# Optimization experiments

Measured on AMD Instinct MI355X. Metric: run time of the kernel, lower is better.

The kernel has to match this reference:

```python
import jax, jax.numpy as jnp
from jax import lax

D_MODEL = 1024
BATCH = 4
SEQ = 8192
DEPTH = 2

RW_HEADS = 8
RW_HEAD_DIM = 64
RW_WIDTH = RW_HEADS * RW_HEAD_DIM
RW_DECAY_RANK = 64
RW_ICLR_RANK = 64
RW_GATE_RANK = 128
RW_COLS = 3 * RW_WIDTH + RW_DECAY_RANK + RW_ICLR_RANK + RW_GATE_RANK
RW_GN_EPS = 64e-5
RET_HEADS = 4
RET_QK_DIM = 64
RET_V_DIM = 128
RET_QK_WIDTH = RET_HEADS * RET_QK_DIM
RET_V_WIDTH = RET_HEADS * RET_V_DIM
RET_COLS = 2 * RET_QK_WIDTH + 2 * RET_V_WIDTH
RET_CHUNK = 128
ROPE_BASE = 10000.0
SG_GROUPS = 4
SG_CHUNK = 128
SG_WIDTH = 512
SG_GROUP_DIM = SG_WIDTH // SG_GROUPS
SG_COLS = 2 * SG_WIDTH
N_BRANCH = 3
BRANCH_WIDTH = 512
GATE_COLS = N_BRANCH * D_MODEL
IN_COLS = RW_COLS + RET_COLS + SG_COLS + GATE_COLS
D_FF = 2816
CONV_WIDTH = 3
EPS = 1e-6


def rmsnorm(x, g):
    xf = x.astype(jnp.float32)
    y = xf * lax.rsqrt(jnp.mean(xf * xf, axis=-1, keepdims=True) + EPS) * g.astype(jnp.float32)
    return y.astype(x.dtype)


def rwkv7_scan(r, w, k, v, kk, a):
    B, S, H, N = r.shape

    def step(state, inp):
        r_t, w_t, k_t, v_t, kk_t, a_t = inp
        sa = jnp.einsum('bhvk,bhk->bhv', state, -kk_t)
        state = (state * w_t[:, :, None, :]
                 + sa[..., None] * (kk_t * a_t)[:, :, None, :]
                 + v_t[..., None] * k_t[:, :, None, :])
        y = jnp.einsum('bhvk,bhk->bhv', state, r_t)
        return state, y

    xs = tuple(jnp.moveaxis(t.astype(jnp.float32), 1, 0) for t in (r, w, k, v, kk, a))
    s0 = jnp.zeros((B, H, N, N), jnp.float32)
    _, ys = lax.scan(step, s0, xs)
    return jnp.moveaxis(ys, 0, 1)


def rwkv7_branch(p, mu, w0, w_up, a0, a_up, g_up, k_k, k_a, r_k, lnx_g, lnx_b):
    B, S, _ = p.shape
    p_prev = jnp.pad(p, ((0, 0), (1, 0), (0, 0)))[:, :S]
    p = p + mu * (p_prev - p)
    cuts = [RW_WIDTH, 2 * RW_WIDTH, 3 * RW_WIDTH, 3 * RW_WIDTH + RW_DECAY_RANK,
            3 * RW_WIDTH + RW_DECAY_RANK + RW_ICLR_RANK]
    r, k, v, wd, ad, gd = jnp.split(p, cuts, axis=-1)
    w = -jax.nn.softplus(-(w0 + jnp.tanh(wd) @ w_up)) - 0.5
    decay = jnp.exp(-jnp.exp(w.astype(jnp.float32)))
    a = jax.nn.sigmoid(a0 + ad @ a_up)
    g = jax.nn.sigmoid(gd) @ g_up
    kk = (k * k_k).astype(jnp.float32)
    k = k * (1.0 + (a - 1.0) * k_a)

    def heads(t):
        return t.reshape(B, S, RW_HEADS, RW_HEAD_DIM)

    r, k, v, decay, a, kk = map(heads, (r, k, v, decay, a, kk))
    kk = kk / jnp.maximum(jnp.sqrt(jnp.sum(kk * kk, axis=-1, keepdims=True)), 1e-12)
    y = rwkv7_scan(r, decay, k, v, kk, a)
    mean = jnp.mean(y, axis=-1, keepdims=True)
    var = jnp.mean(jnp.square(y - mean), axis=-1, keepdims=True)
    y = (y - mean) * lax.rsqrt(var + RW_GN_EPS) * lnx_g + lnx_b
    y = y + jnp.sum(r * k * r_k, axis=-1, keepdims=True) * v
    return (y.reshape(B, S, RW_WIDTH) * g).astype(p.dtype)


def rotary(t, cos, sin):
    t1, t2 = jnp.split(t, 2, axis=-1)
    c = cos[None, :, None, :]
    s = sin[None, :, None, :]
    return jnp.concatenate([t1 * c - t2 * s, t2 * c + t1 * s], axis=-1)


def retention_branch(p, cos, sin):
    B, S, _ = p.shape
    nC = S // RET_CHUNK
    q, k, v, g = jnp.split(p, [RET_QK_WIDTH, 2 * RET_QK_WIDTH, 2 * RET_QK_WIDTH + RET_V_WIDTH], axis=-1)
    q = rotary(q.reshape(B, S, RET_HEADS, RET_QK_DIM), cos, sin)
    k = rotary(k.reshape(B, S, RET_HEADS, RET_QK_DIM), cos, sin) * (RET_QK_DIM ** -0.5)
    v = v.reshape(B, S, RET_HEADS, RET_V_DIM)

    def chunks(t):
        return t.reshape(B, nC, RET_CHUNK, RET_HEADS, t.shape[-1]).transpose(0, 3, 1, 2, 4)

    qc, kc, vc = chunks(q), chunks(k), chunks(v)
    log_gamma = jnp.log(1.0 - 2.0 ** (-5.0 - jnp.arange(RET_HEADS, dtype=jnp.float32)))
    pos = jnp.arange(RET_CHUNK, dtype=jnp.float32)
    diff = pos[:, None] - pos[None, :]
    decay_in = jnp.where(diff[None] >= 0,
                         jnp.exp(jnp.maximum(diff, 0.0)[None] * log_gamma[:, None, None]), 0.0)
    scores = jnp.einsum('bhnid,bhnjd->bhnij', qc, kc) * decay_in[:, None]
    inner = jnp.einsum('bhnij,bhnje->bhnie', scores, vc)
    k_dec = jnp.exp((RET_CHUNK - 1.0 - pos)[None] * log_gamma[:, None])
    kv = jnp.einsum('bhnjd,bhnje,hj->nbhde', kc, vc, k_dec).astype(jnp.float32)
    chunk_decay = jnp.exp(RET_CHUNK * log_gamma)[None, :, None, None]

    def step(R, kv_n):
        return R * chunk_decay + kv_n, R

    _, R_prev = lax.scan(step, jnp.zeros((B, RET_HEADS, RET_QK_DIM, RET_V_DIM), jnp.float32), kv)
    q_dec = jnp.exp((pos + 1.0)[None] * log_gamma[:, None])
    cross = jnp.einsum('bhnid,nbhde,hi->bhnie', qc, R_prev, q_dec)
    y = (inner + cross).transpose(0, 2, 3, 1, 4).reshape(B, S, RET_HEADS, RET_V_DIM)
    y = y * lax.rsqrt(jnp.mean(y * y, axis=-1, keepdims=True) + EPS)
    return (y.reshape(B, S, RET_V_WIDTH) * jax.nn.silu(g)).astype(p.dtype)


def sgu_branch(p, ln_g, ln_b, w_s, b_s):
    B, S, _ = p.shape
    nC = S // SG_CHUNK
    z = jax.nn.gelu(p, approximate=False)
    u, v = jnp.split(z, 2, axis=-1)
    vf = v.astype(jnp.float32)
    mean = jnp.mean(vf, axis=-1, keepdims=True)
    var = jnp.mean(jnp.square(vf - mean), axis=-1, keepdims=True)
    v = ((vf - mean) * lax.rsqrt(var + EPS) * ln_g + ln_b).astype(p.dtype)
    vc = v.reshape(B, nC, SG_CHUNK, SG_GROUPS, SG_GROUP_DIM)
    causal = jnp.tril(jnp.ones((SG_CHUNK, SG_CHUNK), dtype=bool))
    w = jnp.where(causal[None], w_s, 0.0)
    mixed = jnp.einsum('gij,bnjgd->bnigd', w, vc) + b_s.T[:, :, None]
    return u * mixed.reshape(B, S, SG_WIDTH)


def conv_ffn(h, w_up, conv_w, conv_b, w_down):
    S = h.shape[1]
    u = h @ w_up
    up = jnp.pad(u, ((0, 0), (CONV_WIDTH - 1, 0), (0, 0)))
    c = conv_b
    for j in range(CONV_WIDTH):
        c = c + conv_w[j] * up[:, j:j + S]
    gate, val = jnp.split(c, 2, axis=-1)
    return (jax.nn.silu(gate) * val) @ w_down


def _normal(k, shape, scale):
    return scale * jax.random.normal(k, shape, jnp.float32)


def setup_inputs(seed: int = 0) -> dict:
    key = jax.random.key(seed)
    ks = jax.random.split(key, 32)
    L = DEPTH
    f32 = jnp.float32
    return {
        "x": jax.random.normal(ks[0], (BATCH, SEQ, D_MODEL), f32),
        "norm1_g": 1.0 + _normal(ks[1], (L, D_MODEL), 0.05),
        "w_in": _normal(ks[2], (L, D_MODEL, IN_COLS), D_MODEL ** -0.5),
        "rw_mu": jax.random.uniform(ks[3], (L, RW_COLS), f32),
        "rw_w0": jax.random.uniform(ks[4], (L, RW_WIDTH), f32, -6.0, 1.0),
        "rw_w_up": _normal(ks[5], (L, RW_DECAY_RANK, RW_WIDTH), 0.1 * RW_DECAY_RANK ** -0.5),
        "rw_a0": _normal(ks[6], (L, RW_WIDTH), 0.1),
        "rw_a_up": _normal(ks[7], (L, RW_ICLR_RANK, RW_WIDTH), 0.3 * RW_ICLR_RANK ** -0.5),
        "rw_g_up": _normal(ks[8], (L, RW_GATE_RANK, RW_WIDTH), RW_GATE_RANK ** -0.5),
        "rw_k_k": 0.85 + _normal(ks[9], (L, RW_WIDTH), 0.05),
        "rw_k_a": 1.0 + _normal(ks[10], (L, RW_WIDTH), 0.05),
        "rw_r_k": _normal(ks[11], (L, RW_HEADS, RW_HEAD_DIM), 0.1),
        "rw_lnx_g": 1.0 + _normal(ks[12], (L, RW_HEADS, RW_HEAD_DIM), 0.05),
        "rw_lnx_b": _normal(ks[13], (L, RW_HEADS, RW_HEAD_DIM), 0.02),
        "sg_ln_g": 1.0 + _normal(ks[14], (L, SG_WIDTH), 0.05),
        "sg_ln_b": _normal(ks[15], (L, SG_WIDTH), 0.02),
        "sg_w_s": _normal(ks[16], (L, SG_GROUPS, SG_CHUNK, SG_CHUNK), SG_CHUNK ** -0.5),
        "sg_b": 1.0 + _normal(ks[17], (L, SG_GROUPS, SG_CHUNK), 0.1),
        "w_branch": _normal(ks[18], (L, N_BRANCH, BRANCH_WIDTH, D_MODEL), BRANCH_WIDTH ** -0.5),
        "w_out": _normal(ks[19], (L, D_MODEL, D_MODEL), 0.5 * D_MODEL ** -0.5),
        "norm2_g": 1.0 + _normal(ks[20], (L, D_MODEL), 0.05),
        "ffn_w_up": _normal(ks[21], (L, D_MODEL, 2 * D_FF), D_MODEL ** -0.5),
        "ffn_conv_w": _normal(ks[22], (L, CONV_WIDTH, 2 * D_FF), CONV_WIDTH ** -0.5),
        "ffn_conv_b": _normal(ks[23], (L, 2 * D_FF), 0.02),
        "ffn_w_down": _normal(ks[24], (L, D_FF, D_MODEL), 0.5 * D_FF ** -0.5),
        "final_g": 1.0 + _normal(ks[25], (D_MODEL,), 0.05),
    }


def reference(x, norm1_g, w_in, rw_mu, rw_w0, rw_w_up, rw_a0, rw_a_up, rw_g_up, rw_k_k, rw_k_a,
              rw_r_k, rw_lnx_g, rw_lnx_b, sg_ln_g, sg_ln_b, sg_w_s, sg_b, w_branch, w_out,
              norm2_g, ffn_w_up, ffn_conv_w, ffn_conv_b, ffn_w_down, final_g):
    B, S, _ = x.shape
    inv_freq = 1.0 / (ROPE_BASE ** jnp.linspace(0.0, 1.0, RET_QK_DIM // 2, dtype=jnp.float32))
    ang = jnp.arange(S, dtype=jnp.float32)[:, None] * inv_freq[None, :]
    cos, sin = jnp.cos(ang), jnp.sin(ang)
    in_cuts = [RW_COLS, RW_COLS + RET_COLS, RW_COLS + RET_COLS + SG_COLS]
    for l in range(DEPTH):
        h = rmsnorm(x, norm1_g[l])
        p = h @ w_in[l]
        p_rw, p_ret, p_sg, gate_logits = jnp.split(p, in_cuts, axis=-1)
        y_rw = rwkv7_branch(p_rw, rw_mu[l], rw_w0[l], rw_w_up[l], rw_a0[l], rw_a_up[l], rw_g_up[l],
                            rw_k_k[l], rw_k_a[l], rw_r_k[l], rw_lnx_g[l], rw_lnx_b[l])
        y_ret = retention_branch(p_ret, cos, sin)
        y_sg = sgu_branch(p_sg, sg_ln_g[l], sg_ln_b[l], sg_w_s[l], sg_b[l])
        branches = jnp.stack([y_rw, y_ret, y_sg], axis=2)
        proj = jnp.einsum('bsgc,gcd->bsgd', branches, w_branch[l])
        gates = jax.nn.sigmoid(gate_logits.reshape(B, S, N_BRANCH, D_MODEL))
        x = x + jnp.sum(gates * proj, axis=2) @ w_out[l]
        x = x + conv_ffn(rmsnorm(x, norm2_g[l]), ffn_w_up[l], ffn_conv_w[l], ffn_conv_b[l], ffn_w_down[l])
    return rmsnorm(x, final_g)
```

## Files before the change

### kernel.hip

```cpp
#include <hip/hip_runtime.h>
#include <hip/hip_cooperative_groups.h>
#include <cstdio>
#include <cstdint>
namespace cg = cooperative_groups;

#ifndef COOP
#define COOP 1
#endif

#define DEV __device__ __forceinline__
typedef unsigned short u16;
typedef short bf16x8 __attribute__((ext_vector_type(8)));
typedef float f32x16 __attribute__((ext_vector_type(16)));

#define NTHR 512
#define NTOK 32768
#define SEQ 8192
#define DM 1024
#define INC 7424
#define DFF 2816
#define MiB (1048576ull)

#define OFF_ROPE (64ull * 1024)
#define OFF_RSTD (OFF_ROPE + 2 * MiB)
#define OFF_PF (OFF_RSTD + 256ull * 1024)
#define OFF_W (3 * MiB)
#define LW_BYTES (37 * MiB)
#define W_IN 0ull
#define W_BR 15204352ull
#define W_OUT 18350080ull
#define W_UP 20447232ull
#define W_DN 31981568ull
#define W_RWUP 37748736ull
#define W_RAUP 37814272ull
#define W_RGUP 37879808ull
#define W_SGW 38010880ull
#define OFF_XB (77 * MiB)
#define OFF_BIG (141 * MiB)
#define B_PRW 0ull
#define B_YRW 0ull
#define B_YRET (32 * MiB)
#define B_YSG (64 * MiB)
#define B_OPS (112 * MiB)
#define B_PRS (112 * MiB)
#define B_KV (272 * MiB)
#define B_M (112 * MiB)
#define B_PL (304 * MiB)
#define B_SINIT (320 * MiB)
#define B_ACT 0ull
#define WS_NEED (OFF_BIG + 328 * MiB)

struct Params {
  const float* in[26];
  float* out;
  unsigned char* ws;
};

DEV int my_tid() {
  int t = __builtin_amdgcn_workitem_id_x();
  asm volatile("" : "+v"(t));
  return t;
}
DEV u16 f2bf(float f) {
  unsigned u = __float_as_uint(f);
  u += 0x7fffu + ((u >> 16) & 1u);
  return (u16)(u >> 16);
}
DEV float bf2f(u16 h) { return __uint_as_float(((unsigned)h) << 16); }
DEV unsigned pack2(float a, float b) { return (unsigned)f2bf(a) | ((unsigned)f2bf(b) << 16); }
DEV void unpack8(uint4 v, float* f) {
  f[0] = __uint_as_float(v.x << 16); f[1] = __uint_as_float(v.x & 0xffff0000u);
  f[2] = __uint_as_float(v.y << 16); f[3] = __uint_as_float(v.y & 0xffff0000u);
  f[4] = __uint_as_float(v.z << 16); f[5] = __uint_as_float(v.z & 0xffff0000u);
  f[6] = __uint_as_float(v.w << 16); f[7] = __uint_as_float(v.w & 0xffff0000u);
}
DEV uint4 pack8(const float* f) {
  return make_uint4(pack2(f[0], f[1]), pack2(f[2], f[3]), pack2(f[4], f[5]), pack2(f[6], f[7]));
}
template <int CTRL>
DEV float dppmov(float x) {
  return __builtin_bit_cast(float, __builtin_amdgcn_update_dpp(0, __builtin_bit_cast(int, x), CTRL, 0xF, 0xF, true));
}
DEV float red4(float x) { x += dppmov<0xB1>(x); x += dppmov<0x4E>(x); return x; }
DEV float red8(float x) { x = red4(x); x += dppmov<0x141>(x); return x; }
DEV float wave_sum(float x) {
#pragma unroll
  for (int o = 32; o > 0; o >>= 1) x += __shfl_xor(x, o);
  return x;
}
DEV float sigmoidf_(float x) { return 1.f / (1.f + __expf(-x)); }
DEV float siluf_(float x) { return x / (1.f + __expf(-x)); }
DEV float geluf_(float x) { return 0.5f * x * (1.f + erff(x * 0.70710678118654752f)); }

DEV int vbid(int bid, int nb) { return ((nb & 7) == 0) ? (bid & 7) * (nb >> 3) + (bid >> 3) : bid; }
DEV void tile_map(int t, int MTL, int NTL, int& m, int& n) {
  int per = 8 * NTL;
  int g = t / per;
  int r = t - g * per;
  int gm = MTL - g * 8; gm = gm > 8 ? 8 : gm;
  m = g * 8 + r % gm;
  n = r / gm;
}

typedef unsigned u32x4 __attribute__((ext_vector_type(4)));
template <int NA>
struct GStage { u32x4 a0, a1, a2, a3, b0, b1; };
DEV u32x4 g_ld_a(const u16* A, long lda, int g, int azero_below, int arow_max, int ko) {
  const bool z = g < azero_below;
  g = g < 0 ? 0 : g;
  g = g > arow_max ? arow_max : g;
  u32x4 v = *(const u32x4*)(A + (long)g * lda + ko);
  const u32x4 zero = {0u, 0u, 0u, 0u};
  return z ? zero : v;
}
template <int NA>
DEV void g_load(GStage<NA>& S, const u16* A, long lda, int arow, int azero_below, int arow_max,
                const u16* bp0, const u16* bp1, int ko) {
  S.a0 = g_ld_a(A, lda, arow, azero_below, arow_max, ko);
  S.a1 = g_ld_a(A, lda, arow + 64, azero_below, arow_max, ko);
  if constexpr (NA == 4) {
    S.a2 = g_ld_a(A, lda, arow + 128, azero_below, arow_max, ko);
    S.a3 = g_ld_a(A, lda, arow + 192, azero_below, arow_max, ko);
  }
  S.b0 = *(const u32x4*)(bp0 + ko);
  S.b1 = *(const u32x4*)(bp1 + ko);
}
template <int NA>
DEV void g_store(const GStage<NA>& S, u16* An, u16* Bn, int st_off) {
  *(u32x4*)(An + st_off) = S.a0;
  *(u32x4*)(An + st_off + 64 * 72) = S.a1;
  if constexpr (NA == 4) {
    *(u32x4*)(An + st_off + 128 * 72) = S.a2;
    *(u32x4*)(An + st_off + 192 * 72) = S.a3;
  }
  *(u32x4*)(Bn + st_off) = S.b0;
  *(u32x4*)(Bn + st_off + 64 * 72) = S.b1;
}
template <int MT>
DEV void g_compute(f32x16 (&acc)[MT][2], const u16* Ab, const u16* Bb) {
#pragma unroll
  for (int ks = 0; ks < 4; ++ks) {
    bf16x8 a[MT], b[2];
#pragma unroll
    for (int i = 0; i < MT; ++i) a[i] = *(const bf16x8*)(Ab + i * 32 * 72 + ks * 16);
#pragma unroll
    for (int j = 0; j < 2; ++j) b[j] = *(const bf16x8*)(Bb + j * 32 * 72 + ks * 16);
#pragma unroll
    for (int i = 0; i < MT; ++i)
#pragma unroll
      for (int j = 0; j < 2; ++j) acc[i][j] = __builtin_amdgcn_mfma_f32_32x32x16_bf16(a[i], b[j], acc[i][j], 0, 0, 0);
  }
}
template <int MT>
DEV void gemm_tile(f32x16 (&acc)[MT][2], const u16* A, long lda, int arow0, int azero_below, int arow_max,
                   const u16* B, long ldb, int K, u16* smem) {
  constexpr int TM = 128 * MT;
  constexpr int ASZ = TM * 72, BSZ = 128 * 72;
  constexpr int NA = TM / 64;
  const int tid = my_tid(), lane = tid & 63, wave = tid >> 6, wm = wave >> 1, wn = wave & 1;
  const int crow = tid >> 3, ckc = tid & 7;
  GStage<NA> s0, s1;
  const u16* Ak = A + ckc * 8;
  const int arow = arow0 + crow;
  const u16* bp0 = B + (long)crow * ldb + ckc * 8;
  const u16* bp1 = B + (long)(crow + 64) * ldb + ckc * 8;
  const int nk = K >> 6;
  const int arow_l = (wm * 32 * MT + (lane & 31)) * 72 + (lane >> 5) * 8;
  const int brow_l = (wn * 64 + (lane & 31)) * 72 + (lane >> 5) * 8;
  const int st_off = crow * 72 + ckc * 8;
  g_load<NA>(s0, Ak, lda, arow, azero_below, arow_max, bp0, bp1, 0);
  g_store<NA>(s0, smem, smem + ASZ, st_off);
  g_load<NA>(s1, Ak, lda, arow, azero_below, arow_max, bp0, bp1, 64);
  __syncthreads();
  for (int kt = 0; kt < nk; kt += 2) {
    if (kt + 2 < nk) g_load<NA>(s0, Ak, lda, arow, azero_below, arow_max, bp0, bp1, (kt + 2) * 64);
    g_compute<MT>(acc, smem + arow_l, smem + ASZ + brow_l);
// ... 55 lines not shown
  const int arow = arow0 + crow;
  const u16* Bk = B + (long)crow * ldb + ckc * 8;
  const int nk = K >> 6;
  const int arow_l = (wm * 64 + (lane & 31)) * 72 + (lane >> 5) * 8;
  const int brow_l = (wn * 128 + (lane & 31)) * 72 + (lane >> 5) * 8;
  const int st_off = crow * 72 + ckc * 8;
  GStageB s;
  gb_load(s, Ak, lda, arow, arow_max, Bk, ldb, 0);
  gb_store(s, smem, smem + ASZ, st_off, arow, azero_below);
  __syncthreads();
  for (int kt = 0; kt < nk; ++kt) {
    const bool more = kt + 1 < nk;
    if (more) gb_load(s, Ak, lda, arow, arow_max, Bk, ldb, (kt + 1) * 64);
    __builtin_amdgcn_sched_barrier(0);
    const u16* cb = smem + (kt & 1) * (ASZ + BSZ);
    gb_compute(acc, cb + arow_l, cb + ASZ + brow_l);
    __builtin_amdgcn_sched_barrier(0);
    if (more) {
      u16* nb_ = smem + ((kt + 1) & 1) * (ASZ + BSZ);
      gb_store(s, nb_, nb_ + ASZ, st_off, arow, azero_below);
    }
    __syncthreads();
  }
}
#define BIG_ROW(i, e) (wm * 64 + (i) * 32 + ((e) & 3) + 8 * ((e) >> 2) + 4 * (lane >> 5))
#define BIG_COL(j) (wn * 128 + (j) * 32 + (lane & 31))
#define ZERO_BIG(acc)                                   \
  _Pragma("unroll") for (int i_ = 0; i_ < 2; ++i_)      \
  _Pragma("unroll") for (int j_ = 0; j_ < 4; ++j_)      \
  _Pragma("unroll") for (int e_ = 0; e_ < 16; ++e_) acc[i_][j_][e_] = 0.f;

#define ACC_ROW(MT_, i, e) (wm * 32 * (MT_) + (i) * 32 + ((e) & 3) + 8 * ((e) >> 2) + 4 * (lane >> 5))
#define ACC_COL(j) (wn * 64 + (j) * 32 + (lane & 31))

DEV void tconv(const float* src, int K, int N, u16* dst, const float* scale, int mode, float* t, int bid, int nb) {
  const int tid = my_tid();
  const int KT = K >> 6, NT = N >> 6;
  for (int tt = bid; tt < KT * NT; tt += nb) {
    const int kt = tt % KT, nt = tt / KT;
    const int k0 = kt * 64, n0 = nt * 64;
    int sn0 = n0;
    if (mode == 1) { int j = n0 >> 8, c = n0 & 255; sn0 = (c < 128) ? (j * 128 + c) : (DFF + j * 128 + c - 128); }
    {
      const int kk = tid >> 6, n = tid & 63;
#pragma unroll
      for (int i = 0; i < 8; ++i) {
        int k = kk + 8 * i;
        float v = src[(long)(k0 + k) * N + sn0 + n];
        if (scale) v *= scale[k0 + k];
        t[k * 65 + n] = v;
      }
    }
    __syncthreads();
    {
      const int n = tid >> 3, k8 = tid & 7;
      float f[8];
#pragma unroll
      for (int j = 0; j < 8; ++j) f[j] = t[(k8 * 8 + j) * 65 + n];
      *(uint4*)(dst + (long)(n0 + n) * K + k0 + k8 * 8) = pack8(f);
    }
    __syncthreads();
  }
}

DEV void phase_prep(const Params& p, float* smf, int bid, int nb) {
  for (int l = 0; l < 2; ++l) {
    unsigned char* W = p.ws + OFF_W + (size_t)l * LW_BYTES;
    tconv(p.in[2] + (size_t)l * DM * INC, DM, INC, (u16*)(W + W_IN), p.in[1] + l * DM, 0, smf, bid, nb);
    for (int g = 0; g < 3; ++g)
      tconv(p.in[18] + (size_t)(l * 3 + g) * 512 * DM, 512, DM, (u16*)(W + W_BR) + (size_t)g * DM * 512, nullptr, 0, smf, bid, nb);
    tconv(p.in[19] + (size_t)l * DM * DM, DM, DM, (u16*)(W + W_OUT), nullptr, 0, smf, bid, nb);
    tconv(p.in[21] + (size_t)l * DM * 2 * DFF, DM, 2 * DFF, (u16*)(W + W_UP), p.in[20] + l * DM, 1, smf, bid, nb);
    tconv(p.in[24] + (size_t)l * DFF * DM, DFF, DM, (u16*)(W + W_DN), nullptr, 0, smf, bid, nb);
    tconv(p.in[5] + (size_t)l * 64 * 512, 64, 512, (u16*)(W + W_RWUP), nullptr, 0, smf, bid, nb);
    tconv(p.in[7] + (size_t)l * 64 * 512, 64, 512, (u16*)(W + W_RAUP), nullptr, 0, smf, bid, nb);
    tconv(p.in[8] + (size_t)l * 128 * 512, 128, 512, (u16*)(W + W_RGUP), nullptr, 0, smf, bid, nb);
    const float* sw = p.in[16] + (size_t)l * 4 * 128 * 128;
    u16* sd = (u16*)(W + W_SGW);
    for (int idx = bid * NTHR + my_tid(); idx < 4 * 128 * 128; idx += nb * NTHR) {
      int i = (idx >> 7) & 127, j = idx & 127;
      sd[idx] = f2bf(j <= i ? sw[idx] : 0.f);
    }
  }
  float* rc = (float*)(p.ws + OFF_ROPE);
  float* rs = rc + SEQ * 32;
  for (int idx = bid * NTHR + my_tid(); idx < SEQ * 32; idx += nb * NTHR) {
    int pos = idx >> 5, d = idx & 31;
    float lin = (d == 31) ? 1.0f : (float)d * (1.0f / 31.0f);
    float invf = 1.0f / powf(10000.0f, lin);
    float ang = (float)pos * invf;
    double rev = (double)ang * 0.15915494309189533577;
    float fr = (float)(rev - floor(rev));
    rc[idx] = __builtin_amdgcn_cosf(fr);
    rs[idx] = __builtin_amdgcn_sinf(fr);
  }
}

DEV void phase_norm(const float* x, u16* xb, float* rstd, int bid, int nb) {
  const int lane = my_tid() & 63, wave = my_tid() >> 6;
  for (int row = bid * 8 + wave; row < NTOK; row += nb * 8) {
    const float4* xr = (const float4*)(x + (size_t)row * DM);
    float4 v[4];
    float ss = 0.f;
#pragma unroll
    for (int i = 0; i < 4; ++i) {
      v[i] = xr[lane + 64 * i];
      ss += v[i].x * v[i].x + v[i].y * v[i].y + v[i].z * v[i].z + v[i].w * v[i].w;
    }
    ss = wave_sum(ss);
    if (lane == 0) rstd[row] = rsqrtf(ss * (1.0f / DM) + 1e-6f);
    uint2* o = (uint2*)(xb + (size_t)row * DM);
#pragma unroll
    for (int i = 0; i < 4; ++i) o[lane + 64 * i] = make_uint2(pack2(v[i].x, v[i].y), pack2(v[i].z, v[i].w));
  }
}
DEV void phase_final(float* x, const float* g, int bid, int nb) {
  const int lane = my_tid() & 63, wave = my_tid() >> 6;
  for (int row = bid * 8 + wave; row < NTOK; row += nb * 8) {
    float4* xr = (float4*)(x + (size_t)row * DM);
    const float4* gr = (const float4*)g;
    float4 v[4];
    float ss = 0.f;
#pragma unroll
    for (int i = 0; i < 4; ++i) {
      v[i] = xr[lane + 64 * i];
      ss += v[i].x * v[i].x + v[i].y * v[i].y + v[i].z * v[i].z + v[i].w * v[i].w;
    }
    ss = wave_sum(ss);
    float r = rsqrtf(ss * (1.0f / DM) + 1e-6f);
#pragma unroll
    for (int i = 0; i < 4; ++i) {
      float4 gg = gr[lane + 64 * i];
      xr[lane + 64 * i] = make_float4(v[i].x * r * gg.x, v[i].y * r * gg.y, v[i].z * r * gg.z, v[i].w * r * gg.w);
    }
  }
}

DEV void phase_inproj(const u16* xb, const float* rstd, const u16* wt, int N, u16* out, u16* smem, int bid, int nb) {
  const int tid = my_tid(), lane = tid & 63, wave = tid >> 6, wm = wave >> 1, wn = wave & 1;
  const int MTL = NTOK / 256, NTL = N / 256;
  for (int t = vbid(bid, nb); t < MTL * NTL; t += nb) {
    int m, n;
    tile_map(t, MTL, NTL, m, n);
    f32x16 acc[2][4];
    ZERO_BIG(acc);
    gemm_big(acc, xb, DM, m * 256, -(1 << 30), NTOK - 1, wt + (size_t)n * 256 * DM, DM, DM, smem);
#pragma unroll
    for (int i = 0; i < 2; ++i)
#pragma unroll
      for (int e = 0; e < 16; ++e) {
        const int r = BIG_ROW(i, e);
        const float rs = rstd[m * 256 + r];
#pragma unroll
        for (int j = 0; j < 4; ++j) smem[r * 264 + BIG_COL(j)] = f2bf(acc[i][j][e] * rs);
      }
    __syncthreads();
#pragma unroll 4
    for (int k = 0; k < 16; ++k) {
      const int c = tid + NTHR * k;
      const int r = c >> 5, cc = c & 31;
      *(uint4*)(out + (size_t)(m * 256 + r) * N + n * 256 + cc * 8) = *(const uint4*)(smem + r * 264 + cc * 8);
    }
    __syncthreads();
  }
}

#define OPS_STRIDE ((size_t)NTOK * 512)
DEV void phase_rwprep(const Params& p, int l, u16* smem, int bid, int nb) {
  const int tid = my_tid(), lane = tid & 63, wave = tid >> 6, wm = wave >> 1, wn = wave & 1;
  const u16* prw = (const u16*)(p.ws + OFF_BIG + B_PRW);
  u16* ops = (u16*)(p.ws + OFF_BIG + B_OPS);
  unsigned char* W = p.ws + OFF_W + (size_t)l * LW_BYTES;
  const u16* wup = (const u16*)(W + W_RWUP);
  const u16* aup = (const u16*)(W + W_RAUP);
  const u16* gup = (const u16*)(W + W_RGUP);
  const float* mu = p.in[3] + l * 1792;
  const float* w0 = p.in[4] + l * 512;
  const float* a0 = p.in[6] + l * 512;
  u16* T = smem;
  for (int tile = bid; tile < NTOK / 128; tile += nb) {
    const int t0 = tile * 128;
    for (int c = tid; c < 128 * 224; c += NTHR) {
      int tok = c / 224, ch = (c % 224) * 8;
      int t = t0 + tok;
      float cur[8], prv[8], o[8];
      unpack8(*(const uint4*)(prw + (size_t)t * 1792 + ch), cur);
      if ((t & (SEQ - 1)) != 0) unpack8(*(const uint4*)(prw + (size_t)(t - 1) * 1792 + ch), prv);
      else {
#pragma unroll
        for (int j = 0; j < 8; ++j) prv[j] = 0.f;
      }
      float4 m0 = *(const float4*)(mu + ch), m1 = *(const float4*)(mu + ch + 4);
      float mm[8] = {m0.x, m0.y, m0.z, m0.w, m1.x, m1.y, m1.z, m1.w};
#pragma unroll
      for (int j = 0; j < 8; ++j) o[j] = cur[j] + mm[j] * (prv[j] - cur[j]);
      if (ch < 1536) {
        int arr = ch >> 9;
        *(uint4*)(ops + arr * OPS_STRIDE + (size_t)t * 512 + (ch & 511)) = pack8(o);
      } else {
        int cc = ch - 1536;
        if (cc < 64) {
#pragma unroll
          for (int j = 0; j < 8; ++j) o[j] = tanhf(o[j]);
        } else if (cc >= 128) {
#pragma unroll
          for (int j = 0; j < 8; ++j) o[j] = sigmoidf_(o[j]);
        }
        *(uint4*)(T + tok * 264 + cc) = pack8(o);
      }
    }
    __syncthreads();
    for (int nbk = 0; nbk < 4; ++nbk) {
      const int arow = (wm * 32 + (lane & 31)) * 264 + (lane >> 5) * 8;
      const int bn = nbk * 128 + wn * 64 + (lane & 31);
#pragma unroll 1
      for (int which = 0; which < 3; ++which) {
        f32x16 ac[2];
#pragma unroll
        for (int j = 0; j < 2; ++j)
#pragma unroll
          for (int e = 0; e < 16; ++e) ac[j][e] = 0.f;
        const int kd = (which == 2) ? 128 : 64;
        const int aoff = (which == 0) ? 0 : (which == 1 ? 64 : 128);
        const u16* wsrc = (which == 0) ? wup : (which == 1 ? aup : gup);
        for (int ks = 0; ks < kd / 16; ++ks) {
          bf16x8 a1 = *(const bf16x8*)(T + arow + aoff + ks * 16);
#pragma unroll
          for (int j = 0; j < 2; ++j) {
            bf16x8 b1 = *(const bf16x8*)(wsrc + (size_t)(bn + j * 32) * kd + ks * 16 + (lane >> 5) * 8);
            ac[j] = __builtin_amdgcn_mfma_f32_32x32x16_bf16(a1, b1, ac[j], 0, 0, 0);
          }
        }
#pragma unroll
        for (int j = 0; j < 2; ++j) {
          const int ch = nbk * 128 + ACC_COL(j);
// ... 466 lines not shown
    float f0[8] = {a0.x, a0.y, a0.z, a0.w, a1.x, a1.y, a1.z, a1.w};
    float f1[8] = {a2.x, a2.y, a2.z, a2.w, a3.x, a3.y, a3.z, a3.w};
    *(uint4*)(RT + dv * 72 + q * 16) = pack8(f0);
    *(uint4*)(RT + dv * 72 + q * 16 + 8) = pack8(f1);
  }
  __syncthreads();
  f32x16 acc[2];
#pragma unroll
  for (int j = 0; j < 2; ++j)
#pragma unroll
    for (int e = 0; e < 16; ++e) acc[j][e] = 0.f;
#pragma unroll
  for (int ks = 0; ks < 4; ++ks) {
    bf16x8 a = *(const bf16x8*)(Q + (wm * 32 + (lane & 31)) * 72 + ks * 16 + (lane >> 5) * 8);
#pragma unroll
    for (int j = 0; j < 2; ++j) {
      bf16x8 bb = *(const bf16x8*)(Kr + (wn * 64 + j * 32 + (lane & 31)) * 72 + ks * 16 + (lane >> 5) * 8);
      acc[j] = __builtin_amdgcn_mfma_f32_32x32x16_bf16(a, bb, acc[j], 0, 0, 0);
    }
  }
#pragma unroll
  for (int j = 0; j < 2; ++j)
#pragma unroll
    for (int e = 0; e < 16; ++e) {
      const int i = ACC_ROW(1, 0, e), jj = ACC_COL(j);
      const float dcy = (i >= jj) ? exp2f((float)(i - jj) * l2g) : 0.f;
      SP[i * 136 + jj] = f2bf(acc[j][e] * dcy);
    }
  __syncthreads();
#pragma unroll
  for (int j = 0; j < 2; ++j)
#pragma unroll
    for (int e = 0; e < 16; ++e) acc[j][e] = 0.f;
#pragma unroll
  for (int ks = 0; ks < 8; ++ks) {
    bf16x8 a = *(const bf16x8*)(SP + (wm * 32 + (lane & 31)) * 136 + ks * 16 + (lane >> 5) * 8);
#pragma unroll
    for (int j = 0; j < 2; ++j) {
      bf16x8 bb = *(const bf16x8*)(VT + (wn * 64 + j * 32 + (lane & 31)) * 136 + ks * 16 + (lane >> 5) * 8);
      acc[j] = __builtin_amdgcn_mfma_f32_32x32x16_bf16(a, bb, acc[j], 0, 0, 0);
    }
  }
#pragma unroll
  for (int ks = 0; ks < 4; ++ks) {
    bf16x8 a = *(const bf16x8*)(Qd + (wm * 32 + (lane & 31)) * 72 + ks * 16 + (lane >> 5) * 8);
#pragma unroll
    for (int j = 0; j < 2; ++j) {
      bf16x8 bb = *(const bf16x8*)(RT + (wn * 64 + j * 32 + (lane & 31)) * 72 + ks * 16 + (lane >> 5) * 8);
      acc[j] = __builtin_amdgcn_mfma_f32_32x32x16_bf16(a, bb, acc[j], 0, 0, 0);
    }
  }
  __syncthreads();
#pragma unroll
  for (int j = 0; j < 2; ++j)
#pragma unroll
    for (int e = 0; e < 16; ++e) OT[ACC_ROW(1, 0, e) * 132 + ACC_COL(j)] = acc[j][e];
  __syncthreads();
  {
    const int row = tid >> 2, q = tid & 3;
    float o[32];
    float ssq = 0.f;
#pragma unroll
    for (int c = 0; c < 8; ++c) {
      float4 v = *(const float4*)(OT + row * 132 + q * 32 + c * 4);
      o[c * 4] = v.x; o[c * 4 + 1] = v.y; o[c * 4 + 2] = v.z; o[c * 4 + 3] = v.w;
      ssq += v.x * v.x + v.y * v.y + v.z * v.z + v.w * v.w;
    }
    ssq = red4(ssq);
    const float r = rsqrtf(ssq * (1.f / 128.f) + 1e-6f);
    const u16* gp = prs + (t0 + row) * 2560 + 1024 + h * 128 + q * 32;
    u16* op = yret + (t0 + row) * 512 + h * 128 + q * 32;
#pragma unroll
    for (int c = 0; c < 4; ++c) {
      float g[8], ov[8];
      unpack8(*(const uint4*)(gp + c * 8), g);
#pragma unroll
      for (int j = 0; j < 8; ++j) ov[j] = o[c * 8 + j] * r * siluf_(g[j]);
      if (!(n == 0 && row == 0)) *(uint4*)(op + c * 8) = pack8(ov);
    }
  }
  __syncthreads();
}

DEV void phase_merge(const Params& p, int l, u16* smem, int bid, int nb) {
  const int tid = my_tid(), lane = tid & 63, wave = tid >> 6, wm = wave >> 1, wn = wave & 1;
  const u16* xb = (const u16*)(p.ws + OFF_XB);
  const float* rstd = (const float*)(p.ws + OFF_RSTD);
  unsigned char* W = p.ws + OFF_W + (size_t)l * LW_BYTES;
  const u16* win = (const u16*)(W + W_IN);
  const u16* wbr = (const u16*)(W + W_BR);
  u16* M = (u16*)(p.ws + OFF_BIG + B_M);
  const int MTL = NTOK / 128, NTL = DM / 128;
  for (int t = vbid(bid, nb); t < MTL * NTL; t += nb) {
    int m, n;
    tile_map(t, MTL, NTL, m, n);
    f32x16 ms[1][2];
#pragma unroll
    for (int j = 0; j < 2; ++j)
#pragma unroll
      for (int e = 0; e < 16; ++e) ms[0][j][e] = 0.f;
    for (int g = 0; g < 3; ++g) {
      const u16* yg = (const u16*)(p.ws + OFF_BIG + (g == 0 ? B_YRW : (g == 1 ? B_YRET : B_YSG)));
      f32x16 ab[1][2], ag[1][2];
#pragma unroll
      for (int j = 0; j < 2; ++j)
#pragma unroll
        for (int e = 0; e < 16; ++e) { ab[0][j][e] = 0.f; ag[0][j][e] = 0.f; }
      gemm_tile<1>(ab, yg, 512, m * 128, -(1 << 30), NTOK - 1, wbr + ((size_t)g * DM + n * 128) * 512, 512, 512, smem);
      gemm_tile<1>(ag, xb, DM, m * 128, -(1 << 30), NTOK - 1, win + ((size_t)(4352 + g * DM + n * 128)) * DM, DM, DM, smem);
#pragma unroll
      for (int e = 0; e < 16; ++e) {
        const float rs = rstd[m * 128 + ACC_ROW(1, 0, e)];
#pragma unroll
        for (int j = 0; j < 2; ++j) ms[0][j][e] += sigmoidf_(ag[0][j][e] * rs) * ab[0][j][e];
        if ((e & 3) == 3) __builtin_amdgcn_sched_barrier(0);
      }
    }
#pragma unroll
    for (int e = 0; e < 16; ++e) {
      const size_t row = m * 128 + ACC_ROW(1, 0, e);
#pragma unroll
      for (int j = 0; j < 2; ++j) M[row * DM + n * 128 + ACC_COL(j)] = f2bf(ms[0][j][e]);
    }
  }
}

DEV void phase_resgemm(const u16* A, int K, const u16* wt, const float* xin, float* xout, u16* smem, int bid, int nb) {
  const int tid = my_tid(), lane = tid & 63, wave = tid >> 6, wm = wave >> 1, wn = wave & 1;
  const int MTL = NTOK / 256, NTL = DM / 256;
  for (int t = vbid(bid, nb); t < MTL * NTL; t += nb) {
    int m, n;
    tile_map(t, MTL, NTL, m, n);
    f32x16 acc[2][4];
    ZERO_BIG(acc);
    gemm_big(acc, A, K, m * 256, -(1 << 30), NTOK - 1, wt + (size_t)n * 256 * K, K, K, smem);
    float* F = (float*)smem;
#pragma unroll
    for (int i = 0; i < 2; ++i) {
#pragma unroll
      for (int e = 0; e < 16; ++e) {
        const int lr = wm * 32 + (e & 3) + 8 * (e >> 2) + 4 * (lane >> 5);
#pragma unroll
        for (int j = 0; j < 4; ++j) F[lr * 260 + BIG_COL(j)] = acc[i][j][e];
      }
      __syncthreads();
#pragma unroll 4
      for (int k = 0; k < 16; ++k) {
        const int c = tid + NTHR * k;
        const int lr = c >> 6, cc = c & 63;
        const size_t row = (size_t)m * 256 + (lr >> 5) * 64 + i * 32 + (lr & 31);
        const size_t o = row * DM + n * 256 + cc * 4;
        const float4 v = *(const float4*)(F + lr * 260 + cc * 4);
        const float4 x = *(const float4*)(xin + o);
        *(float4*)(xout + o) = make_float4(x.x + v.x, x.y + v.y, x.z + v.z, x.w + v.w);
      }
      __syncthreads();
    }
  }
}

DEV void phase_ffnup(const Params& p, int l, u16* smem, int bid, int nb) {
  const int tid = my_tid(), lane = tid & 63, wave = tid >> 6, wm = wave >> 1, wn = wave & 1;
  const u16* xb = (const u16*)(p.ws + OFF_XB);
  const float* rstd = (const float*)(p.ws + OFF_RSTD);
  const u16* wup = (const u16*)(p.ws + OFF_W + (size_t)l * LW_BYTES + W_UP);
  u16* act = (u16*)(p.ws + OFF_BIG + B_ACT);
  const float* cw = p.in[22] + (size_t)l * 3 * 2 * DFF;
  const float* cb = p.in[23] + (size_t)l * 2 * DFF;
  u16* U = smem;
  const int MPB = 33;
  const int MTL = 4 * MPB, NTL = DFF / 128;
  for (int t = vbid(bid, nb); t < MTL * NTL; t += nb) {
    int m, n;
    tile_map(t, MTL, NTL, m, n);
    const int b = m / MPB, mi = m % MPB;
    const int tokbase = b * SEQ + mi * 254 - 2;
    f32x16 acc[2][4];
    ZERO_BIG(acc);
    gemm_big(acc, xb, DM, tokbase, b * SEQ, NTOK - 1, wup + (size_t)n * 256 * DM, DM, DM, smem);
#pragma unroll
    for (int i = 0; i < 2; ++i)
#pragma unroll
      for (int e = 0; e < 16; ++e) {
        const int r = BIG_ROW(i, e);
        int tk = tokbase + r; tk = tk < 0 ? 0 : (tk > NTOK - 1 ? NTOK - 1 : tk);
        const float rs = rstd[tk];
#pragma unroll
        for (int j = 0; j < 4; ++j) U[r * 264 + BIG_COL(j)] = f2bf(acc[i][j][e] * rs);
      }
    __syncthreads();
    {
      const int c = tid & 127, rg = tid >> 7;
      const int gcol = n * 128 + c, vcol = DFF + n * 128 + c;
      const float wg0 = cw[gcol], wg1 = cw[2 * DFF + gcol], wg2 = cw[4 * DFF + gcol], bg = cb[gcol];
      const float wv0 = cw[vcol], wv1 = cw[2 * DFF + vcol], wv2 = cw[4 * DFF + vcol], bv = cb[vcol];
      const int r0 = 2 + rg * 64;
      const int rend = (r0 + 64 > 256) ? 256 : r0 + 64;
      float g2 = bf2f(U[(r0 - 2) * 264 + c]), g1 = bf2f(U[(r0 - 1) * 264 + c]);
      float v2 = bf2f(U[(r0 - 2) * 264 + 128 + c]), v1 = bf2f(U[(r0 - 1) * 264 + 128 + c]);
      const int tend = (b + 1) * SEQ;
      for (int r = r0; r < rend; ++r) {
        const float g0 = bf2f(U[r * 264 + c]), v0 = bf2f(U[r * 264 + 128 + c]);
        const float cg = bg + wg0 * g2 + wg1 * g1 + wg2 * g0;
        const float cv = bv + wv0 * v2 + wv1 * v1 + wv2 * v0;
        const int tk = tokbase + r;
        if (tk < tend) act[(size_t)tk * DFF + n * 128 + c] = f2bf(siluf_(cg) * cv);
        g2 = g1; g1 = g0; v2 = v1; v1 = v0;
      }
    }
    __syncthreads();
  }
}

#define PF_COLS 3328
DEV void first_tok_proj(const Params& p, int l, const float* xcur, int bid, int nb) {
  float* PF = (float*)(p.ws + OFF_PF);
  const float* w = p.in[2] + (size_t)l * DM * INC;
  const float* g1 = p.in[1] + l * DM;
  for (int task = bid; task < 4 * 7; task += nb) {
    const int b = task / 7, c = (task % 7) * 512 + my_tid();
    if (c < PF_COLS) {
      const float* xr = xcur + (size_t)b * SEQ * DM;
      float acc = 0.f, ss = 0.f;
      for (int k = 0; k < DM; ++k) {
        const float xv = xr[k];
        ss += xv * xv;
        acc += xv * g1[k] * w[(size_t)k * INC + c];
      }
      PF[b * PF_COLS + c] = acc * rsqrtf(ss * (1.0f / DM) + 1e-6f);
    }
  }
}
DEV void first_tok_fix(const Params& p, int l, float* smf, int bid, int nb) {
  const int tid = my_tid(), lane = tid & 63;
  const float* PF = (const float*)(p.ws + OFF_PF);
  u16* yrw = (u16*)(p.ws + OFF_BIG + B_YRW);
  u16* yret = (u16*)(p.ws + OFF_BIG + B_YRET);
  const float* mu = p.in[3] + l * 1792;
  for (int task = bid; task < 48; task += nb) {
    const int b = task / 12, hh = task % 12;
    const float* pf = PF + b * PF_COLS;
    const size_t t0 = (size_t)b * SEQ;
    __syncthreads();
    if (hh < 8) {
      const int h = hh;
      if (tid < 64) smf[tid] = pf[1600 + tid] * (1.f - mu[1600 + tid]);
      if (tid < 128) smf[64 + tid] = sigmoidf_(pf[1664 + tid] * (1.f - mu[1664 + tid]));
      __syncthreads();
      if (tid < 64) {
        const int ch = h * 64 + tid;
        const float r = pf[ch] * (1.f - mu[ch]);
        const float k = pf[512 + ch] * (1.f - mu[512 + ch]);
        const float v = pf[1024 + ch] * (1.f - mu[1024 + ch]);
        const float* aup = p.in[7] + (size_t)l * 64 * 512;
        const float* gup = p.in[8] + (size_t)l * 128 * 512;
        float al = p.in[6][l * 512 + ch], g = 0.f;
        for (int j = 0; j < 64; ++j) al += smf[j] * aup[j * 512 + ch];
        for (int j = 0; j < 128; ++j) g += smf[64 + j] * gup[j * 512 + ch];
        const float a = sigmoidf_(al);
        const float kp = k * (1.f + (a - 1.f) * p.in[10][l * 512 + ch]);
        const float s = wave_sum(kp * r);
        const float bon = wave_sum(r * kp * p.in[11][l * 512 + ch]);
        const float y = v * s;
        const float mean = wave_sum(y) * (1.f / 64.f);
        const float d = y - mean;
        const float var = wave_sum(d * d) * (1.f / 64.f);
        const float o = (d * rsqrtf(var + 64e-5f) * p.in[12][l * 512 + ch] + p.in[13][l * 512 + ch] + bon * v) * g;
        yrw[t0 * 512 + ch] = f2bf(o);
      }
    } else {
      const int h = hh - 8;
      float part = 0.f;
      if (tid < 64) part = pf[1792 + h * 64 + tid] * pf[1792 + 256 + h * 64 + tid];
      if (tid < 64) { part = wave_sum(part); if (lane == 0) smf[0] = part * 0.125f; }
      __syncthreads();
      const float s = smf[0];
      float y = 0.f;
      if (tid < 128) y = s * pf[1792 + 512 + h * 128 + tid];
      float q = wave_sum(y * y);
      if (tid < 128 && lane == 0) smf[1 + (tid >> 6)] = q;
      __syncthreads();
      if (tid < 128) {
        const float ms = (smf[1] + smf[2]) * (1.f / 128.f);
        const float g = pf[1792 + 1024 + h * 128 + tid];
        yret[t0 * 512 + h * 128 + tid] = f2bf(y * rsqrtf(ms + 1e-6f) * siluf_(g));
      }
    }
  }
}

#define NPHASE 32
template <int ph>
DEV void run_phase(const Params& p, unsigned char* smraw, int bid, int nb) {
  u16* smem = (u16*)smraw;
  float* smf = (float*)smraw;
  float* xo = p.out;
  u16* xb = (u16*)(p.ws + OFF_XB);
  float* rstd = (float*)(p.ws + OFF_RSTD);
  if (ph == 0) { phase_prep(p, smf, bid, nb); return; }
  if (ph == NPHASE - 1) { phase_final(xo, p.in[25], bid, nb); return; }
  const int l = (ph - 1) / 15, s = (ph - 1) % 15;
  const float* xcur = (l == 0) ? p.in[0] : xo;
  unsigned char* W = p.ws + OFF_W + (size_t)l * LW_BYTES;
  switch (s) {
    case 0: phase_norm(xcur, xb, rstd, bid, nb); break;
    case 1: phase_inproj(xb, rstd, (const u16*)(W + W_IN), 1792, (u16*)(p.ws + OFF_BIG + B_PRW), smem, bid, nb); break;
    case 2: phase_rwprep(p, l, smem, bid, nb); break;
    case 3: phase_scan<1>(p, l, smf, bid, nb); break;
    case 4: phase_scanprop(p, smf, bid, nb); first_tok_proj(p, l, xcur, nb - 1 - bid, nb); break;
    case 5: phase_scan<3>(p, l, smf, bid, nb); break;
    case 6: phase_inproj(xb, rstd, (const u16*)(W + W_IN) + (size_t)1792 * DM, 2560, (u16*)(p.ws + OFF_BIG + B_PRS), smem, bid, nb); break;
    case 7:
      for (int u = bid; u < 1024; u += nb) ret_kv_unit(p, u, smem);
      for (int u = bid; u < 256; u += nb) sgu_unit(p, l, u, smem);
      break;
    case 8: phase_retprefix(p, bid, nb); break;
    case 9:
      for (int u = bid; u < 1024; u += nb) ret_out_unit(p, u, smem);
      first_tok_fix(p, l, smf, nb - 1 - bid, nb);
      break;
    case 10: phase_merge(p, l, smem, bid, nb); break;
    case 11: phase_resgemm((const u16*)(p.ws + OFF_BIG + B_M), DM, (const u16*)(W + W_OUT), xcur, xo, smem, bid, nb); break;
    case 12: phase_norm(xo, xb, rstd, bid, nb); break;
    case 13: phase_ffnup(p, l, smem, bid, nb); break;
    case 14: phase_resgemm((const u16*)(p.ws + OFF_BIG + B_ACT), DFF, (const u16*)(W + W_DN), xo, xo, smem, bid, nb); break;
  }
}

DEV void gsync(unsigned* ctr, unsigned& target) {
  asm volatile("s_waitcnt vmcnt(0)" ::: "memory");
  __syncthreads();
  if (my_tid() == 0) {
    target += gridDim.x;
    __builtin_amdgcn_fence(__ATOMIC_RELEASE, "agent");
    asm volatile("s_waitcnt vmcnt(0)" ::: "memory");
    __hip_atomic_fetch_add(ctr, 1u, __ATOMIC_RELAXED, __HIP_MEMORY_SCOPE_AGENT);
    while (__hip_atomic_load(ctr, __ATOMIC_RELAXED, __HIP_MEMORY_SCOPE_AGENT) < target) __builtin_amdgcn_s_sleep(2);
    __builtin_amdgcn_fence(__ATOMIC_ACQUIRE, "agent");
    asm volatile("s_waitcnt vmcnt(0)" ::: "memory");
  }
  __syncthreads();
}

#if COOP
template <int PH>
DEV void run_seq(const Params& p, unsigned char* smraw, cg::grid_group& grid, unsigned& target) {
  int bid_ = blockIdx.x;
  asm volatile("" : "+s"(bid_));
  run_phase<PH>(p, smraw, bid_, gridDim.x);
  if constexpr (PH + 1 < NPHASE) {
    if constexpr (PH == 0) grid.sync();
    else gsync((unsigned*)p.ws, target);
    run_seq<PH + 1>(p, smraw, grid, target);
  }
}
__global__ void __launch_bounds__(NTHR) mega(Params p) {
  __shared__ __align__(16) unsigned char smraw[147456];
  cg::grid_group grid = cg::this_grid();
  unsigned target = 0;
  run_seq<0>(p, smraw, grid, target);
}
#else
template <int PH>
__global__ void __launch_bounds__(NTHR) phk(Params p) {
  __shared__ __align__(16) unsigned char smraw[147456];
  run_phase<PH>(p, smraw, blockIdx.x, gridDim.x);
}
template <int PH>
static void launch_seq(const Params& p, hipStream_t stream) {
  phk<PH><<<256, NTHR, 0, stream>>>(p);
  if constexpr (PH + 1 < NPHASE) launch_seq<PH + 1>(p, stream);
}
#endif

extern "C" void kernel_launch(void* const* d_in, const int* in_sizes, int n_in, void* d_out, int out_size, void* d_ws,
                              size_t ws_size, hipStream_t stream) {
  Params p{};
  for (int i = 0; i < 26; ++i) p.in[i] = (const float*)d_in[i];
  p.out = (float*)d_out;
  p.ws = (unsigned char*)d_ws;
  if (ws_size < WS_NEED) { fprintf(stderr, "workspace too small: %zu < %llu\n", ws_size, (unsigned long long)WS_NEED); return; }
#if COOP
  static int grid_blocks = 0;
  if (!grid_blocks) {
    int dev = 0, cus = 0, per_cu = 0;
    hipGetDevice(&dev);
    hipDeviceGetAttribute(&cus, hipDeviceAttributeMultiprocessorCount, dev);
    hipOccupancyMaxActiveBlocksPerMultiprocessor(&per_cu, mega, NTHR, 0);
    if (per_cu > 1) per_cu = 1;
    grid_blocks = cus * per_cu;
  }
  hipMemsetAsync(d_ws, 0, 256, stream);
  void* args[] = {&p};
  hipError_t e = hipLaunchCooperativeKernel((void*)mega, dim3(grid_blocks), dim3(NTHR), args, 0, stream);
  if (e != hipSuccess) fprintf(stderr, "cooperative launch failed: %s (grid %d)\n", hipGetErrorString(e), grid_blocks);
#else
  launch_seq<0>(p, stream);
#endif
}
```

Measured before the change: 6.978 ms.

## Fuse RMSNorm statistics and bf16 cast into residual GEMM epilogues

The residual GEMM epilogue now also writes the bf16 copy of the updated activations and accumulates per-row sum-of-squares with atomics. This removes the standalone norm phases (three of four) and their grid-wide barriers. Consumers compute rstd from the stored sum of squares, and the prep phase zeros the accumulators. The wave reduction is also rewritten using DPP plus readlanes. The cost is atomic traffic in the epilogue and a fused-in reduction per float4 group.

```diff
diff --git a/kernel.hip b/kernel.hip
--- a/kernel.hip
+++ b/kernel.hip
@@ -23,7 +23,7 @@
 
 #define OFF_ROPE (64ull * 1024)
 #define OFF_RSTD (OFF_ROPE + 2 * MiB)
-#define OFF_PF (OFF_RSTD + 256ull * 1024)
+#define OFF_PF (OFF_RSTD + 640ull * 1024)
 #define OFF_W (3 * MiB)
 #define LW_BYTES (37 * MiB)
 #define W_IN 0ull
@@ -84,14 +84,17 @@
 DEV float red4(float x) { x += dppmov<0xB1>(x); x += dppmov<0x4E>(x); return x; }
 DEV float red8(float x) { x = red4(x); x += dppmov<0x141>(x); return x; }
 DEV float wave_sum(float x) {
-#pragma unroll
-  for (int o = 32; o > 0; o >>= 1) x += __shfl_xor(x, o);
-  return x;
+  x = red8(x);
+  x += dppmov<0x140>(x);
+  const int xi = __builtin_bit_cast(int, x);
+  return __builtin_bit_cast(float, __builtin_amdgcn_readlane(xi, 0)) + __builtin_bit_cast(float, __builtin_amdgcn_readlane(xi, 16)) +
+         __builtin_bit_cast(float, __builtin_amdgcn_readlane(xi, 32)) + __builtin_bit_cast(float, __builtin_amdgcn_readlane(xi, 48));
 }
 DEV float sigmoidf_(float x) { return 1.f / (1.f + __expf(-x)); }
 DEV float siluf_(float x) { return x / (1.f + __expf(-x)); }
 DEV float geluf_(float x) { return 0.5f * x * (1.f + erff(x * 0.70710678118654752f)); }
 
+DEV float rstd_of(const float* ssq, int row) { return rsqrtf(ssq[row] * (1.0f / DM) + 1e-6f); }
 DEV int vbid(int bid, int nb) { return ((nb & 7) == 0) ? (bid & 7) * (nb >> 3) + (bid >> 3) : bid; }
 DEV void tile_map(int t, int MTL, int NTL, int& m, int& n) {
   int per = 8 * NTL;
@@ -313,6 +316,10 @@
       sd[idx] = f2bf(j <= i ? sw[idx] : 0.f);
     }
   }
+  {
+    float* sq = (float*)(p.ws + OFF_RSTD) + NTOK;
+    for (int idx = bid * NTHR + my_tid(); idx < 3 * NTOK; idx += nb * NTHR) sq[idx] = 0.f;
+  }
   float* rc = (float*)(p.ws + OFF_ROPE);
   float* rs = rc + SEQ * 32;
   for (int idx = bid * NTHR + my_tid(); idx < SEQ * 32; idx += nb * NTHR) {
@@ -339,7 +346,7 @@
       ss += v[i].x * v[i].x + v[i].y * v[i].y + v[i].z * v[i].z + v[i].w * v[i].w;
     }
     ss = wave_sum(ss);
-    if (lane == 0) rstd[row] = rsqrtf(ss * (1.0f / DM) + 1e-6f);
+    if (lane == 0) rstd[row] = ss;
     uint2* o = (uint2*)(xb + (size_t)row * DM);
 #pragma unroll
     for (int i = 0; i < 4; ++i) o[lane + 64 * i] = make_uint2(pack2(v[i].x, v[i].y), pack2(v[i].z, v[i].w));
@@ -381,7 +388,7 @@
 #pragma unroll
       for (int e = 0; e < 16; ++e) {
         const int r = BIG_ROW(i, e);
-        const float rs = rstd[m * 256 + r];
+        const float rs = rstd_of(rstd, m * 256 + r);
 #pragma unroll
         for (int j = 0; j < 4; ++j) smem[r * 264 + BIG_COL(j)] = f2bf(acc[i][j][e] * rs);
       }
@@ -1014,10 +1021,9 @@
   __syncthreads();
 }
 
-DEV void phase_merge(const Params& p, int l, u16* smem, int bid, int nb) {
+DEV void phase_merge(const Params& p, int l, const float* rstd, u16* smem, int bid, int nb) {
   const int tid = my_tid(), lane = tid & 63, wave = tid >> 6, wm = wave >> 1, wn = wave & 1;
   const u16* xb = (const u16*)(p.ws + OFF_XB);
-  const float* rstd = (const float*)(p.ws + OFF_RSTD);
   unsigned char* W = p.ws + OFF_W + (size_t)l * LW_BYTES;
   const u16* win = (const u16*)(W + W_IN);
   const u16* wbr = (const u16*)(W + W_BR);
@@ -1042,7 +1048,7 @@
       gemm_tile<1>(ag, xb, DM, m * 128, -(1 << 30), NTOK - 1, win + ((size_t)(4352 + g * DM + n * 128)) * DM, DM, DM, smem);
 #pragma unroll
       for (int e = 0; e < 16; ++e) {
-        const float rs = rstd[m * 128 + ACC_ROW(1, 0, e)];
+        const float rs = rstd_of(rstd, m * 128 + ACC_ROW(1, 0, e));
 #pragma unroll
         for (int j = 0; j < 2; ++j) ms[0][j][e] += sigmoidf_(ag[0][j][e] * rs) * ab[0][j][e];
         if ((e & 3) == 3) __builtin_amdgcn_sched_barrier(0);
@@ -1057,7 +1063,7 @@
   }
 }
 
-DEV void phase_resgemm(const u16* A, int K, const u16* wt, const float* xin, float* xout, u16* smem, int bid, int nb) {
+DEV void phase_resgemm(const u16* A, int K, const u16* wt, const float* xin, float* xout, u16* xbo, float* ssq, u16* smem, int bid, int nb) {
   const int tid = my_tid(), lane = tid & 63, wave = tid >> 6, wm = wave >> 1, wn = wave & 1;
   const int MTL = NTOK / 256, NTL = DM / 256;
   for (int t = vbid(bid, nb); t < MTL * NTL; t += nb) {
@@ -1084,17 +1090,22 @@
         const size_t o = row * DM + n * 256 + cc * 4;
         const float4 v = *(const float4*)(F + lr * 260 + cc * 4);
         const float4 x = *(const float4*)(xin + o);
-        *(float4*)(xout + o) = make_float4(x.x + v.x, x.y + v.y, x.z + v.z, x.w + v.w);
+        const float4 y = make_float4(x.x + v.x, x.y + v.y, x.z + v.z, x.w + v.w);
+        *(float4*)(xout + o) = y;
+        if (xbo) {
+          *(uint2*)(xbo + o) = make_uint2(pack2(y.x, y.y), pack2(y.z, y.w));
+          const float sq = wave_sum(y.x * y.x + y.y * y.y + y.z * y.z + y.w * y.w);
+          if (lane == 0) atomicAdd(ssq + row, sq);
+        }
       }
       __syncthreads();
     }
   }
 }
 
-DEV void phase_ffnup(const Params& p, int l, u16* smem, int bid, int nb) {
+DEV void phase_ffnup(const Params& p, int l, const float* rstd, u16* smem, int bid, int nb) {
   const int tid = my_tid(), lane = tid & 63, wave = tid >> 6, wm = wave >> 1, wn = wave & 1;
   const u16* xb = (const u16*)(p.ws + OFF_XB);
-  const float* rstd = (const float*)(p.ws + OFF_RSTD);
   const u16* wup = (const u16*)(p.ws + OFF_W + (size_t)l * LW_BYTES + W_UP);
   u16* act = (u16*)(p.ws + OFF_BIG + B_ACT);
   const float* cw = p.in[22] + (size_t)l * 3 * 2 * DFF;
@@ -1116,7 +1127,7 @@
       for (int e = 0; e < 16; ++e) {
         const int r = BIG_ROW(i, e);
         int tk = tokbase + r; tk = tk < 0 ? 0 : (tk > NTOK - 1 ? NTOK - 1 : tk);
-        const float rs = rstd[tk];
+        const float rs = rstd_of(rstd, tk);
 #pragma unroll
         for (int j = 0; j < 4; ++j) U[r * 264 + BIG_COL(j)] = f2bf(acc[i][j][e] * rs);
       }
@@ -1228,20 +1239,22 @@
   float* smf = (float*)smraw;
   float* xo = p.out;
   u16* xb = (u16*)(p.ws + OFF_XB);
-  float* rstd = (float*)(p.ws + OFF_RSTD);
+  float* ssq_all = (float*)(p.ws + OFF_RSTD);
   if (ph == 0) { phase_prep(p, smf, bid, nb); return; }
   if (ph == NPHASE - 1) { phase_final(xo, p.in[25], bid, nb); return; }
   const int l = (ph - 1) / 15, s = (ph - 1) % 15;
   const float* xcur = (l == 0) ? p.in[0] : xo;
   unsigned char* W = p.ws + OFF_W + (size_t)l * LW_BYTES;
+  float* ssq1 = ssq_all + (size_t)(2 * l) * NTOK;
+  float* ssq2 = ssq_all + (size_t)(2 * l + 1) * NTOK;
   switch (s) {
-    case 0: phase_norm(xcur, xb, rstd, bid, nb); break;
-    case 1: phase_inproj(xb, rstd, (const u16*)(W + W_IN), 1792, (u16*)(p.ws + OFF_BIG + B_PRW), smem, bid, nb); break;
+    case 0: if (l == 0) phase_norm(xcur, xb, ssq1, bid, nb); break;
+    case 1: phase_inproj(xb, ssq1, (const u16*)(W + W_IN), 1792, (u16*)(p.ws + OFF_BIG + B_PRW), smem, bid, nb); break;
     case 2: phase_rwprep(p, l, smem, bid, nb); break;
     case 3: phase_scan<1>(p, l, smf, bid, nb); break;
     case 4: phase_scanprop(p, smf, bid, nb); first_tok_proj(p, l, xcur, nb - 1 - bid, nb); break;
     case 5: phase_scan<3>(p, l, smf, bid, nb); break;
-    case 6: phase_inproj(xb, rstd, (const u16*)(W + W_IN) + (size_t)1792 * DM, 2560, (u16*)(p.ws + OFF_BIG + B_PRS), smem, bid, nb); break;
+    case 6: phase_inproj(xb, ssq1, (const u16*)(W + W_IN) + (size_t)1792 * DM, 2560, (u16*)(p.ws + OFF_BIG + B_PRS), smem, bid, nb); break;
     case 7:
       for (int u = bid; u < 1024; u += nb) ret_kv_unit(p, u, smem);
       for (int u = bid; u < 256; u += nb) sgu_unit(p, l, u, smem);
@@ -1251,12 +1264,18 @@
       for (int u = bid; u < 1024; u += nb) ret_out_unit(p, u, smem);
       first_tok_fix(p, l, smf, nb - 1 - bid, nb);
       break;
-    case 10: phase_merge(p, l, smem, bid, nb); break;
-    case 11: phase_resgemm((const u16*)(p.ws + OFF_BIG + B_M), DM, (const u16*)(W + W_OUT), xcur, xo, smem, bid, nb); break;
-    case 12: phase_norm(xo, xb, rstd, bid, nb); break;
-    case 13: phase_ffnup(p, l, smem, bid, nb); break;
-    case 14: phase_resgemm((const u16*)(p.ws + OFF_BIG + B_ACT), DFF, (const u16*)(W + W_DN), xo, xo, smem, bid, nb); break;
-  }
+    case 10: phase_merge(p, l, ssq1, smem, bid, nb); break;
+    case 11: phase_resgemm((const u16*)(p.ws + OFF_BIG + B_M), DM, (const u16*)(W + W_OUT), xcur, xo, xb, ssq2, smem, bid, nb); break;
+    case 12: break;
+    case 13: phase_ffnup(p, l, ssq2, smem, bid, nb); break;
+    case 14:
+      if (l == 0) phase_resgemm((const u16*)(p.ws + OFF_BIG + B_ACT), DFF, (const u16*)(W + W_DN), xo, xo, xb, ssq_all + (size_t)2 * NTOK, smem, bid, nb);
+      else phase_resgemm((const u16*)(p.ws + OFF_BIG + B_ACT), DFF, (const u16*)(W + W_DN), xo, xo, nullptr, nullptr, smem, bid, nb);
+      break;
+  }
+}
+DEV constexpr bool phase_empty(int ph) {
+  return ph >= 1 && ph < NPHASE - 1 && (((ph - 1) % 15 == 12) || ((ph - 1) % 15 == 0 && (ph - 1) / 15 == 1));
 }
 
 DEV void gsync(unsigned* ctr, unsigned& target) {
@@ -1277,13 +1296,17 @@
 #if COOP
 template <int PH>
 DEV void run_seq(const Params& p, unsigned char* smraw, cg::grid_group& grid, unsigned& target) {
-  int bid_ = blockIdx.x;
-  asm volatile("" : "+s"(bid_));
-  run_phase<PH>(p, smraw, bid_, gridDim.x);
-  if constexpr (PH + 1 < NPHASE) {
-    if constexpr (PH == 0) grid.sync();
-    else gsync((unsigned*)p.ws, target);
+  if constexpr (phase_empty(PH)) {
     run_seq<PH + 1>(p, smraw, grid, target);
+  } else {
+    int bid_ = blockIdx.x;
+    asm volatile("" : "+s"(bid_));
+    run_phase<PH>(p, smraw, bid_, gridDim.x);
+    if constexpr (PH + 1 < NPHASE) {
+      if constexpr (PH == 0) grid.sync();
+      else gsync((unsigned*)p.ws, target);
+      run_seq<PH + 1>(p, smraw, grid, target);
+    }
   }
 }
 __global__ void __launch_bounds__(NTHR) mega(Params p) {
```

New measurement: 6.948 ms. Within noise of the previous version (-0.4%).
